# Performance work log

Hardware: AMD Instinct MI355X
Metric: run time of the kernel (lower is better)

The kernel has to match this reference:

```python
import math
import jax, jax.numpy as jnp
from jax import lax

D_MODEL = 1024
BATCH = 4
SEQ = 4096
DEPTH = 4
DEC_BATCH = 32
DEC_SEQ = 64
PAST_LEN = 2048

CHUNK = 64
Q_BLOCK = 128
N_MEM = 256
D_FF = 4096
EPS = 1e-6

SSM_WIDTH = 256
SSM_GROUP = 16
SSM_GROUPS = SSM_WIDTH // SSM_GROUP
SSM_STATE = 64
SSM_DT_MIN = 1e-3
SSM_DT_MAX = 1e-1
ATT_HEADS = 4
ATT_HEAD_DIM = 64
ATT_HALF = ATT_HEAD_DIM // 2
ATT_WIDTH = ATT_HEADS * ATT_HEAD_DIM
CONV_WIDTH = 256
CONV_K = 31
GMLP_WIDTH = 256
GMLP_HEADS = 4
GMLP_HEAD_DIM = GMLP_WIDTH // GMLP_HEADS
GMLP_CHUNK = 128
X_HEADS = 4
X_HEAD_DIM = 128
X_WIDTH = X_HEADS * X_HEAD_DIM

OFF_SSM = 0
OFF_Q = OFF_SSM + SSM_WIDTH
OFF_K = OFF_Q + ATT_WIDTH
OFF_V = OFF_K + ATT_WIDTH
OFF_CONV = OFF_V + ATT_WIDTH
OFF_GMLP = OFF_CONV + 2 * CONV_WIDTH
IN_WIDTH = OFF_GMLP + 2 * GMLP_WIDTH
MIX_WIDTH = SSM_WIDTH + ATT_WIDTH + CONV_WIDTH + GMLP_WIDTH


def rms_norm(x, g):
    xf = x.astype(jnp.float32)
    y = xf * lax.rsqrt(jnp.mean(xf * xf, axis=-1, keepdims=True) + EPS)
    return (y * g.astype(jnp.float32)).astype(x.dtype)


def layer_norm(x, g, b):
    xf = x.astype(jnp.float32)
    mu = jnp.mean(xf, axis=-1, keepdims=True)
    var = jnp.mean(jnp.square(xf - mu), axis=-1, keepdims=True)
    y = (xf - mu) * lax.rsqrt(var + EPS) * g.astype(jnp.float32) + b.astype(jnp.float32)
    return y.astype(x.dtype)


def swiglu_ffn(h, w_gate, w_up, w_down):
    return (jax.nn.silu(h @ w_gate) * (h @ w_up)) @ w_down


def s5_mixer(u, s0_re, s0_im, a_re, a_im, b_re, b_im, c_re, c_im, d, log_dt, w_glu, b_glu):
    f32 = jnp.float32
    bt, t, _ = u.shape
    ug = u.astype(f32).reshape(bt, t, SSM_GROUPS, SSM_GROUP)
    lam = lax.complex(a_re.astype(f32), a_im.astype(f32))
    dt = jnp.exp(log_dt.astype(f32))[:, None]
    a_bar = jnp.exp(lam * dt)
    b_c = lax.complex(b_re.astype(f32), b_im.astype(f32))
    b_bar = ((a_bar - 1.0) / lam)[..., None] * b_c
    bu = jnp.einsum('btgc,gpc->btgp', ug.astype(jnp.complex64), b_bar)
    a_seq = jnp.broadcast_to(a_bar, bu.shape)

    def combine(e1, e2):
        return e1[0] * e2[0], e2[0] * e1[1] + e2[1]

    a_cum, s = lax.associative_scan(combine, (a_seq, bu), axis=1)
    s0 = lax.complex(s0_re.astype(f32), s0_im.astype(f32))
    s = s + a_cum * s0[:, None]
    c_c = lax.complex(c_re.astype(f32), c_im.astype(f32))
    y = jnp.real(jnp.einsum('btgp,gcp->btgc', s, c_c)) + d.astype(f32) * ug
    y = y.reshape(bt, t, SSM_WIDTH)
    g = jax.nn.gelu(y)
    out = g * jax.nn.sigmoid(g @ w_glu.astype(f32) + b_glu.astype(f32))
    s_last = s[:, -1]
    return out.astype(u.dtype), jnp.real(s_last).astype(s0_re.dtype), jnp.imag(s_last).astype(s0_re.dtype)


def alibi_slopes():
    return 2.0 ** (-8.0 * jnp.arange(1, ATT_HEADS + 1, dtype=jnp.float32) / ATT_HEADS)


def diff_attention(q, k, v, q_pos, k_pos, lam, lam_init, g_head):
    f32 = jnp.float32
    bt, tq = q.shape[0], q.shape[1]
    blk = min(tq, Q_BLOCK)
    nblk = tq // blk
    kf = k.astype(f32)
    vf = v.astype(f32)
    k1, k2 = kf[..., :ATT_HALF], kf[..., ATT_HALF:]
    slopes = alibi_slopes()
    k_chunk = k_pos // CHUNK
    scale = ATT_HALF ** -0.5

    def block(args):
        qb, qp = args
        qb = qb.astype(f32) * scale
        dist = jnp.abs(qp[:, None] - k_pos[None, :]).astype(f32)
        visible = k_chunk[None, :] <= (qp // CHUNK)[:, None]
        bias = jnp.where(visible[None], -slopes[:, None, None] * dist[None], -jnp.inf)
        a1 = jax.nn.softmax(jnp.einsum('bqhd,bkhd->bhqk', qb[..., :ATT_HALF], k1) + bias, axis=-1)
        a2 = jax.nn.softmax(jnp.einsum('bqhd,bkhd->bhqk', qb[..., ATT_HALF:], k2) + bias, axis=-1)
        return jnp.einsum('bhqk,bkhd->bqhd', a1 - lam * a2, vf)

    qb = q.reshape(bt, nblk, blk, ATT_HEADS, ATT_HEAD_DIM).transpose(1, 0, 2, 3, 4)
    qpb = q_pos.reshape(nblk, blk)
    o = lax.map(block, (qb, qpb))
    o = o.transpose(1, 0, 2, 3, 4).reshape(bt, tq, ATT_HEADS, ATT_HEAD_DIM)
    o = o * lax.rsqrt(jnp.mean(o * o, axis=-1, keepdims=True) + EPS) * g_head.astype(f32)
    o = o * (1.0 - lam_init)
    return o.reshape(bt, tq, ATT_WIDTH).astype(q.dtype)


def causal_depthwise_conv(z, buf, w, b):
    zp = jnp.concatenate([buf.astype(z.dtype), z], axis=1)
    y = lax.conv_general_dilated(zp, w[:, None, :].astype(z.dtype), window_strides=(1,), padding='VALID',
                                 dimension_numbers=('NWC', 'WIO', 'NWC'), feature_group_count=z.shape[-1])
    return y + b.astype(z.dtype), zp[:, -(CONV_K - 1):]


def conformer_conv(p, buf, w, b, ln_g, ln_b, w_pw):
    z = p[..., :CONV_WIDTH] * jax.nn.sigmoid(p[..., CONV_WIDTH:])
    y, new_buf = causal_depthwise_conv(z, buf, w, b)
    y = jax.nn.silu(layer_norm(y, ln_g, ln_b))
    return y @ w_pw, new_buf


def chunk_spatial_gating(p, ln_g, ln_b, ws, bs):
    bt, t, _ = p.shape
    z = jax.nn.gelu(p)
    u, v = z[..., :GMLP_WIDTH], z[..., GMLP_WIDTH:]
    v = layer_norm(v, ln_g, ln_b)
    L = min(t, GMLP_CHUNK)
    nc = t // L
    mask = jnp.tril(jnp.ones((L, L), dtype=bool))
    w = jnp.where(mask, ws[:, :L, :L], 0.0).astype(v.dtype)
    vc = v.reshape(bt, nc, L, GMLP_HEADS, GMLP_HEAD_DIM)
    mixed = jnp.einsum('hij,bcjhd->bcihd', w, vc) + bs[:, :L].T.astype(v.dtype)[None, None, :, :, None]
    return u * mixed.reshape(bt, t, GMLP_WIDTH), v


def memory_cross_attention(h, mem_k, mem_v, wq, wo):
    f32 = jnp.float32
    bt, t, _ = h.shape
    q = (h @ wq).reshape(bt, t, X_HEADS, X_HEAD_DIM).astype(f32) * (X_HEAD_DIM ** -0.5)
    a = jax.nn.softmax(jnp.einsum('bqhd,bkhd->bhqk', q, mem_k.astype(f32)), axis=-1)
    o = jnp.einsum('bhqk,bkhd->bqhd', a, mem_v.astype(f32)).reshape(bt, t, X_WIDTH)
    return o.astype(h.dtype) @ wo


def encoder_layer(x, prm, lam_init, attn_past, s0_re, s0_im, conv_buf, mem_k, mem_v):
    f32 = jnp.float32
    bt, t, _ = x.shape
    x = x + 0.5 * swiglu_ffn(rms_norm(x, prm['ffn1_norm']), prm['ffn1_w_gate'], prm['ffn1_w_up'], prm['ffn1_w_down'])
    h = rms_norm(x, prm['mix_norm'])
    proj = h @ prm['w_in']
    a_out, s_re, s_im = s5_mixer(proj[..., OFF_SSM:OFF_Q], s0_re, s0_im, prm['ssm_a_re'], prm['ssm_a_im'],
                                 prm['ssm_b_re'], prm['ssm_b_im'], prm['ssm_c_re'], prm['ssm_c_im'],
                                 prm['ssm_d'], prm['ssm_log_dt'], prm['ssm_w_glu'], prm['ssm_b_glu'])
    q = proj[..., OFF_Q:OFF_K].reshape(bt, t, ATT_HEADS, ATT_HEAD_DIM)
    k = proj[..., OFF_K:OFF_V].reshape(bt, t, ATT_HEADS, ATT_HEAD_DIM)
    v = proj[..., OFF_V:OFF_CONV].reshape(bt, t, ATT_HEADS, ATT_HEAD_DIM)
    if attn_past is None:
        past = 0
        k_all, v_all = k, v
    else:
        past = attn_past[0].shape[1]
        k_all = jnp.concatenate([attn_past[0].astype(k.dtype), k], axis=1)
        v_all = jnp.concatenate([attn_past[1].astype(v.dtype), v], axis=1)
    q_pos = past + jnp.arange(t, dtype=jnp.int32)
    k_pos = jnp.arange(past + t, dtype=jnp.int32)
    lam = (jnp.exp(jnp.dot(prm['lq1'].astype(f32), prm['lk1'].astype(f32)))
           - jnp.exp(jnp.dot(prm['lq2'].astype(f32), prm['lk2'].astype(f32))) + lam_init)
    b_out = diff_attention(q, k_all, v_all, q_pos, k_pos, lam, lam_init, prm['dattn_norm'])
    c_out, new_buf = conformer_conv(proj[..., OFF_CONV:OFF_GMLP], conv_buf, prm['conv_w'], prm['conv_b'],
                                    prm['conv_ln_g'], prm['conv_ln_b'], prm['conv_w_pw'])
    d_out, gmlp_v = chunk_spatial_gating(proj[..., OFF_GMLP:IN_WIDTH], prm['gmlp_ln_g'], prm['gmlp_ln_b'],
                                         prm['gmlp_ws'], prm['gmlp_bs'])
    mix = jnp.concatenate([a_out, b_out, c_out.astype(x.dtype), d_out.astype(x.dtype)], axis=-1)
    x = x + mix @ prm['w_out']
    x = x + memory_cross_attention(rms_norm(x, prm['xattn_norm']), mem_k, mem_v, prm['xattn_wq'], prm['xattn_wo'])
    x = x + 0.5 * swiglu_ffn(rms_norm(x, prm['ffn2_norm']), prm['ffn2_w_gate'], prm['ffn2_w_up'], prm['ffn2_w_down'])
    return x, k, v, s_re, s_im, new_buf, gmlp_v


def setup_inputs(seed: int = 0) -> dict:
    key = jax.random.key(seed)
    ks = iter(jax.random.split(key, 80))
    f32 = jnp.float32
    L = DEPTH

    def nrm(shape, scale=1.0):
        return scale * jax.random.normal(next(ks), shape, f32)

    def gain(shape):
        return 1.0 + 0.05 * jax.random.normal(next(ks), shape, f32)

    n_idx = jnp.arange(SSM_STATE, dtype=f32)
    return {
        'x_prompt': nrm((BATCH, SEQ, D_MODEL)),
        'x_sample': nrm((DEC_BATCH, DEC_SEQ, D_MODEL)),
        'mem_prompt': nrm((BATCH, N_MEM, D_MODEL)),
# ... rest of the reference not shown
```

## Files before the change

kernel.hip:

```cpp
#include <hip/hip_runtime.h>
#include <cstdio>
#include <cstdint>

#define GAS __attribute__((address_space(1)))
#define LAS __attribute__((address_space(3)))
typedef unsigned short bf16;
typedef unsigned u32x4 __attribute__((ext_vector_type(4)));
typedef unsigned u32x2 __attribute__((ext_vector_type(2)));
typedef float f32x4 __attribute__((ext_vector_type(4)));
typedef float f32x2 __attribute__((ext_vector_type(2)));
typedef short bf16x8 __attribute__((ext_vector_type(8)));
typedef short s16x4 __attribute__((ext_vector_type(4)));
typedef GAS unsigned gu32;
#define DI __device__ __forceinline__

constexpr int DM = 1024, DEPTH = 4, DFF = 4096, INW = 2048, XW = 512;
constexpr int BP = 4, TP = 4096, BS = 32, TS = 64, PAST = 2048, NMEM = 256;
constexpr int NP = BP * TP, NS = BS * TS, MT = NP + NS;
constexpr float EPS = 1e-6f;
constexpr float LOG2E = 1.4426950408889634f;

constexpr size_t MiB = 1u << 20, KiB = 1024;
constexpr size_t WS_CTL = 0, CTL_ZERO_BYTES = 128 * KiB;
constexpr size_t WS_W = 1 * MiB, LW = 59 * MiB;
constexpr size_t W_GU1 = 0, W_D1 = 16 * MiB, W_IN = 25 * MiB, W_OUT = 29 * MiB, W_Q = 31 * MiB, W_O = 32 * MiB, W_GU2 = 33 * MiB, W_D2 = 49 * MiB, W_SMALL = 58 * MiB;
constexpr int ALD = DFF + 64;
constexpr size_t S_WGLU = 0, S_WPW = 128 * KiB, S_GMLPW = 256 * KiB, S_BBART = 384 * KiB, S_CMT = 448 * KiB, S_AB = 512 * KiB, S_A64 = 520 * KiB, S_A256 = 528 * KiB, S_LAM = 536 * KiB;
constexpr size_t WS_WKV = WS_W + 4 * LW;
constexpr size_t WS_MEMN = WS_WKV + 8 * MiB;
constexpr size_t WS_MK = WS_MEMN + 2 * MiB, WS_MV = WS_MK + 4 * MiB;
constexpr size_t WS_X = WS_MV + 4 * MiB;
constexpr size_t WS_XN = WS_X + 72 * MiB;
constexpr size_t WS_ACT = WS_XN + 36 * MiB;
constexpr size_t WS_P = WS_ACT, WS_MIX = WS_ACT + 72 * MiB, WS_Q = WS_ACT + 108 * MiB, WS_OX = WS_ACT + 126 * MiB;
constexpr size_t WS_SLAB = WS_ACT + 148 * MiB;
constexpr size_t WS_SSME = WS_SLAB + 64 * MiB;
constexpr size_t WS_SSP = WS_SSME + 2 * MiB;
constexpr size_t WS_RSTD = WS_SSP + 21 * MiB;
constexpr size_t WS_END = WS_RSTD + 2 * MiB;

constexpr int CW_TMO = 0, CW_BAR = 4096, CW_CNT = 16384, CW_CNTX = 20480;

constexpr size_t O_YP = 0, O_YS = O_YP + (size_t)NP * DM, O_PK = O_YS + (size_t)NS * DM, O_PV = O_PK + (size_t)DEPTH * NP * 256,
                 O_PSR = O_PV + (size_t)DEPTH * NP * 256, O_PSI = O_PSR + DEPTH * BP * 1024, O_PCV = O_PSI + DEPTH * BP * 1024,
                 O_PMK = O_PCV + DEPTH * BP * 30 * 256, O_PMV = O_PMK + (size_t)DEPTH * BP * NMEM * XW, O_SK = O_PMV + (size_t)DEPTH * BP * NMEM * XW,
                 O_SV = O_SK + (size_t)DEPTH * NS * 256, O_SSR = O_SV + (size_t)DEPTH * NS * 256, O_SSI = O_SSR + DEPTH * BS * 1024,
                 O_SCV = O_SSI + DEPTH * BS * 1024, O_SGV = O_SCV + DEPTH * BS * 30 * 256, O_END = O_SGV + (size_t)DEPTH * NS * 256;

enum { I_XP = 0, I_XS, I_MEM, I_CK, I_CV, I_SRE, I_SIM, I_SCONV, I_CMK, I_CMV, I_F1N, I_F1G, I_F1U, I_F1D, I_MIXN, I_WIN, I_WOUT,
       I_AR, I_AI, I_BR, I_BI, I_CR, I_CI, I_SD, I_LDT, I_WGLU, I_BGLU, I_LQ1, I_LK1, I_LQ2, I_LK2, I_DNORM,
       I_CW, I_CB, I_CLG, I_CLB, I_CPW, I_GLG, I_GLB, I_GWS, I_GBS, I_XN, I_MEMNORM, I_XWQ, I_XWK, I_XWV, I_XWO,
       I_F2N, I_F2G, I_F2U, I_F2D, I_FINAL, N_IN };

constexpr int LDS_BYTES = 163840, LDS_MAIN = 159744, LDSCTL_OFF = LDS_MAIN, LDS_RS = 131072;
constexpr int NWAVES = 8, NTHR = 512;

#define RLX_AGENT __ATOMIC_RELAXED, __HIP_MEMORY_SCOPE_AGENT
#define LDS_WAIT() asm volatile("s_waitcnt lgkmcnt(0)" ::: "memory")
#define VM_WAIT() asm volatile("s_waitcnt vmcnt(0)" ::: "memory")
typedef __bf16 hwbf16x2 __attribute__((ext_vector_type(2)));
DI unsigned pk2(float lo, float hi) { const f32x2 v = {lo, hi}; return __builtin_bit_cast(unsigned, __builtin_convertvector(v, hwbf16x2)); }
DI unsigned f2bf(float f) { return pk2(f, f) & 0xffffu; }
DI float bf2f(unsigned short b) { return __builtin_bit_cast(float, (unsigned)b << 16); }
DI float bflo(unsigned w) { return __builtin_bit_cast(float, w << 16); }
DI float bfhi(unsigned w) { return __builtin_bit_cast(float, w & 0xffff0000u); }
DI float fast_exp2(float x) { return __builtin_amdgcn_exp2f(x); }
DI float fast_rcp(float x) { return __builtin_amdgcn_rcpf(x); }
DI float sigmoidf_(float x) { return fast_rcp(1.f + fast_exp2(-LOG2E * x)); }
DI float siluf_(float x) { return x * sigmoidf_(x); }
DI float gelu_tanh(float x) { const float z = 0.7978845608028654f * (x + 0.044715f * x * x * x); return x * fast_rcp(1.f + fast_exp2(-2.f * LOG2E * z)); }
template <int N> DI void wave_sum_n(float (&v)[N]) {
#pragma unroll
    for (int o = 1; o < 64; o <<= 1) {
        float t[N];
#pragma unroll
        for (int i = 0; i < N; ++i) t[i] = __shfl_xor(v[i], o);
#pragma unroll
        for (int i = 0; i < N; ++i) v[i] += t[i]; }
}
DI float wave_sum(float v) {
#pragma unroll
    for (int o = 1; o < 64; o <<= 1) v += __shfl_xor(v, o);
    return v;
}

#define XB_TMO      128
#define XB_XCNT(j)  (256  + 64 * (j))
#define XB_XSUB(j)  (1280 + 64 * (j))
#define XB_XGEN(j)  (2304 + 64 * (j))
#define XB_TOP      3328
#define XB_TOPGEN   3392
#define XCD_BAR_WORDS 3456
#define XB_SPIN_CAP (1u << 18)
DI unsigned xb_ld(unsigned* p)              { return __hip_atomic_load(p, __ATOMIC_RELAXED, __HIP_MEMORY_SCOPE_AGENT); }
DI unsigned xb_add(unsigned* p, unsigned v) { return __hip_atomic_fetch_add(p, v, __ATOMIC_RELAXED, __HIP_MEMORY_SCOPE_AGENT); }
DI unsigned xb_xcc_id() { return (unsigned)__builtin_amdgcn_s_getreg((3 << 11) | 20) & 0xFu; }
#define XB_SPIN(cond, bar) do { unsigned _sp = 0; while (cond) { __builtin_amdgcn_s_sleep(1); \
    if ((++_sp & 255u) == 0u) { if (xb_ld(&(bar)[XB_TMO])) break; if (_sp > XB_SPIN_CAP) { atomicAdd(&(bar)[XB_TMO], 1u); break; } } } } while (0)
struct XcdBarrier { unsigned* bar; unsigned x; volatile LAS unsigned* st; };
DI XcdBarrier xcd_barrier_post(unsigned* bar, volatile LAS unsigned* st) {
    XcdBarrier b; b.bar = bar; b.x = xb_xcc_id(); b.st = st;
    if (threadIdx.x == 0) (void)xb_add(&bar[XB_XCNT(b.x)], 1u);
    return b;
}
DI void xcd_barrier_complete(unsigned* bar, unsigned x, unsigned& nloc, unsigned& nx, unsigned& rank) {
    const unsigned G = gridDim.x * gridDim.y * gridDim.z;
    unsigned sum, cnt, mine, rk, sp = 0u;
    for (;;) {
        sum = 0u; cnt = 0u; mine = 0u; rk = 0u;
#pragma unroll
        for (unsigned j = 0; j < 16; ++j) { const unsigned c = xb_ld(&bar[XB_XCNT(j)]); sum += c; cnt += (c > 0u) ? 1u : 0u; mine = (j == x) ? c : mine; rk += (j < x && c > 0u) ? 1u : 0u; }
        if (sum == G) break;
        __builtin_amdgcn_s_sleep(1);
        if ((++sp & 255u) == 0u) { if (xb_ld(&bar[XB_TMO])) break; if (sp > XB_SPIN_CAP) { atomicAdd(&bar[XB_TMO], 1u); break; } }
    }
    nloc = mine > 0u ? mine : 1u; nx = cnt > 0u ? cnt : 1u; rank = rk;
}
DI void xcd_barrier(const XcdBarrier& b) {
    asm volatile("s_waitcnt vmcnt(0)" ::: "memory");
    __syncthreads();
    if (threadIdx.x == 0) {
        unsigned* bar = b.bar;
        __builtin_amdgcn_s_waitcnt(0);
        unsigned nloc = b.st[0], nx = b.st[1];
        if (nloc == 0u) { unsigned rk = 0u; xcd_barrier_complete(bar, b.x, nloc, nx, rk); b.st[0] = nloc; b.st[1] = nx; b.st[2] = rk; }
        const unsigned old = xb_add(&bar[XB_XSUB(b.x)], 1u);
        const unsigned gen = old / nloc;
        if (old + 1u == (gen + 1u) * nloc) {
            __builtin_amdgcn_fence(__ATOMIC_RELEASE, "agent");
            asm volatile("s_waitcnt vmcnt(0)" ::: "memory");
            const unsigned og = xb_add(&bar[XB_TOP], 1u);
            const unsigned tg = og / nx;
            if (og + 1u == (tg + 1u) * nx) xb_add(&bar[XB_TOPGEN], 1u);
            else XB_SPIN(xb_ld(&bar[XB_TOPGEN]) == tg, bar);
            __builtin_amdgcn_fence(__ATOMIC_ACQUIRE, "agent");
            xb_add(&bar[XB_XGEN(b.x)], 1u);
            asm volatile("s_waitcnt vmcnt(0)" ::: "memory");
        } else {
            XB_SPIN(xb_ld(&bar[XB_XGEN(b.x)]) == gen, bar);
            __builtin_amdgcn_fence(__ATOMIC_ACQUIRE, "agent");
            asm volatile("s_waitcnt vmcnt(0)" ::: "memory");
        }
    }
    __syncthreads();
}

namespace pg8 {
constexpr int BM = 256, BK = 64, HALF = 128, HTB = HALF * BK * 2, STAGE_BYTES = 8 * HTB;
__host__ __device__ __forceinline__ int lds_byte(int r, int c) { const int st = (r >> 4) * 2 + (c >> 5), rr = r & 15, cc = c & 31, ob = rr * 64 + cc * 2; return st * 1024 + (ob ^ (((ob >> 9) & 1) << 5)); }
__host__ __device__ __forceinline__ void stage_rc(int b, int& R, int& C) { const int st = b / 1024, sb = b % 1024, swz = sb ^ (((sb >> 9) & 1) << 5); R = (st >> 1) * 16 + swz / 64; C = (st & 1) * 32 + (swz % 64) / 2; }
__host__ __device__ __forceinline__ int perm32(int rho) { const int n = rho >> 4, i = rho & 15; return 8 * (i >> 2) + 4 * n + (i & 3); }

struct Unit { const char* a; const char* b; int pm, pn, nt, kind, aux, ui; };

DI void tile_of(int L, int nM, int nN, int& pm, int& pn) {
    const int nwg = nM * nN; int wgid = L; { const int q = nwg / 8, r = nwg % 8, xcd = wgid % 8, off = wgid / 8; wgid = (xcd < r ? xcd * (q + 1) : r * (q + 1) + (xcd - r) * q) + off; }
    const int nig = 8 * nN, gid = wgid / nig, fm = gid * 8, gsz = (nM - fm) < 8 ? (nM - fm) : 8;
    pm = fm + ((wgid % nig) % gsz); pn = (wgid % nig) / gsz;
// ... 431 lines not shown
}
#define MFMA16(a, b, c) __builtin_amdgcn_mfma_f32_16x16x32_bf16((a), (b), (c), 0, 0, 0)
constexpr int CNT_CONV = 0, CNT_GMLP = 1, CNT_ATTN = 2, CNT_SSM2 = 3, CNT_XATTN = 4, CNT_SSM1DONE = 10, CNT_CVT = 11;
DI gu32* cnt_word(const Frame& F, int l, int k) { return F.ctl + CW_CNT + 64 * (l * 16 + k); }
DI int next_unit(const Frame& F, gu32* ctr) {
    __syncthreads();
    if (F.tid == 0) F.MISC[4] = __hip_atomic_fetch_add(ctr, 1u, RLX_AGENT);
    __syncthreads();
    return __builtin_amdgcn_readfirstlane((int)F.MISC[4]);
}
DI unsigned deal_prefetch(const Frame& F, gu32* ctr) { unsigned t = 0u; if (F.tid == 0) t = __hip_atomic_fetch_add(ctr, 1u, RLX_AGENT); return t; }
DI int deal_publish(const Frame& F, unsigned t) {
    __syncthreads();
    if (F.tid == 0) F.MISC[4] = t;
    __syncthreads();
    return __builtin_amdgcn_readfirstlane((int)F.MISC[4]);
}
#define DEAL_LOOP(F, ctr, N, BODY) do { gu32* _c = (ctr); int u = F.bid; while (u < (N)) { const unsigned _t = deal_prefetch(F, _c); BODY; u = deal_publish(F, _t) + F.G; } __syncthreads(); } while (0)
#define DEAL_LOOP_DYN(F, ctr, N, BODY) do { gu32* _c = (ctr); int u = next_unit(F, _c); while (u < (N)) { const unsigned _t = deal_prefetch(F, _c); BODY; u = deal_publish(F, _t); } __syncthreads(); } while (0)
DI void signal_done(const Frame& F, gu32* ctr) { asm volatile("s_waitcnt vmcnt(0)" ::: "memory"); __syncthreads(); if (F.tid == 0) (void)__hip_atomic_fetch_add(ctr, 1u, RLX_AGENT); }
DI void signal_done_release(const Frame& F, gu32* ctr) {
    asm volatile("s_waitcnt vmcnt(0)" ::: "memory"); __syncthreads();
    if (F.tid == 0) { __builtin_amdgcn_fence(__ATOMIC_RELEASE, "agent"); asm volatile("s_waitcnt vmcnt(0)" ::: "memory"); (void)__hip_atomic_fetch_add(ctr, 1u, RLX_AGENT); }
}
DI void wait_done(const Frame& F, gu32* ctr, unsigned need) {
    if (F.tid == 0) { unsigned sp = 0; while (__hip_atomic_load(ctr, RLX_AGENT) < need) { __builtin_amdgcn_s_sleep(2); if (++sp > (1u << 22)) break; }
        __builtin_amdgcn_fence(__ATOMIC_ACQUIRE, "agent"); asm volatile("s_waitcnt vmcnt(0)" ::: "memory"); }
    __syncthreads();
}
DI bf16x8 zero8() { return (bf16x8){0, 0, 0, 0, 0, 0, 0, 0}; }
DI bf16x8 ld8g(const bf16* p) { return __builtin_bit_cast(bf16x8, *(const u32x4*)p); }
DI bf16x8 ld8l(const LAS unsigned char* p) { return *(const LAS bf16x8*)p; }
DI bf16x8 cat44(u32x2 lo, u32x2 hi) { u32x4 w; w.x = lo.x; w.y = lo.y; w.z = hi.x; w.w = hi.y; return __builtin_bit_cast(bf16x8, w); }
DI void lds_barrier() { asm volatile("s_waitcnt lgkmcnt(0)" ::: "memory"); __builtin_amdgcn_s_barrier(); asm volatile("" ::: "memory"); }
constexpr int CV_PER = 2;
static_assert(BT_LAYER % CV_PER == 0 && BT_EARLY % CV_PER == 0, "conversion units");
DI void cvt_unit(const Args& a, const Frame& F, int it0) {
    LAS float* T = (LAS float*)F.lds;
    int n0 = 0, n1 = 0; f32x4 w[16];
    BigDesc d = big_desc(a, it0, n0); big_load(d, F.tid, w);
#pragma unroll 1
    for (int i = 0; i < CV_PER; ++i) {
        big_to_lds(d, F.tid, w, T);
        lds_barrier();
        BigDesc dn = d;
        if (i + 1 < CV_PER) { dn = big_desc(a, it0 + i + 1, n1); big_load(dn, F.tid, w); }
        big_store(d, n0, F.tid, T);
        lds_barrier();
        d = dn; n0 = n1;
    }
}
typedef short v4i16_t __attribute__((ext_vector_type(4)));
DI u32x2 tr4(const LAS unsigned char* p) { return __builtin_bit_cast(u32x2, __builtin_amdgcn_ds_read_tr16_b64_v4i16((LAS v4i16_t*)p)); }
DI bf16x8 packp(f32x4 a, f32x4 b) { return __builtin_bit_cast(bf16x8, pack8(a, b)); }

DI void mm64_loadb(const bf16* WT, int wave, int lane, bf16x8 (&bfr)[2][8]) {
    const int fr = lane & 15, fq = lane >> 4;
#pragma unroll
    for (int ct = 0; ct < 2; ++ct)
#pragma unroll
        for (int ks = 0; ks < 8; ++ks) bfr[ct][ks] = ld8g(WT + (size_t)(32 * wave + 16 * ct + fr) * 256 + 32 * ks + 8 * fq);
}
DI void mm64_compute(const LAS unsigned char* A, int lda_b, const bf16x8 (&bfr)[2][8], int lane, f32x4 (&acc)[4][2]) {
    const int fr = lane & 15, fq = lane >> 4;
#pragma unroll
    for (int rt = 0; rt < 4; ++rt) { acc[rt][0] = (f32x4){0.f, 0.f, 0.f, 0.f}; acc[rt][1] = (f32x4){0.f, 0.f, 0.f, 0.f}; }
// ... 479 lines not shown
    const float i1 = 1.f / l1, i2 = lam / l2;
    float ss = 0.f;
#pragma unroll
    for (int dt = 0; dt < 4; ++dt)
#pragma unroll
        for (int j = 0; j < 4; ++j) { const float o = S.O1[dt][j] * i1 - S.O2[dt][j] * i2; S.O1[dt][j] = o; ss += o * o; }
    ss += __shfl_xor(ss, 16); ss += __shfl_xor(ss, 32);
    const float rs = (1.f - lam_init) / sqrtf(ss * (1.f / 64.f) + EPS);
    bf16* op = MIX + (size_t)(qrow0 + qr + fr) * DM + 256 + h * 64 + 4 * fq;
#pragma unroll
    for (int dt = 0; dt < 4; ++dt) { const f32x4 gn = *(const f32x4*)(a.in[I_DNORM] + l * 64 + 16 * dt + 4 * fq);
        u32x2 w; w.x = pk2(S.O1[dt][0] * rs * gn[0], S.O1[dt][1] * rs * gn[1]); w.y = pk2(S.O1[dt][2] * rs * gn[2], S.O1[dt][3] * rs * gn[3]);
        *(u32x2*)(op + 16 * dt) = w; }
}
constexpr int AT_UNITS = 576;
template <int VAR>
DI void attn_unit(const Args& a, const Frame& F, int l, int unit) {
    if (unit >= 112 && unit < 176) { const int u = unit - 112, b = u >> 1, hp = u & 1;
        attn_segment<VAR>(a, F, l, NP + b * 64, PAST, hp, 33, 32, a.in[I_CK] + (size_t)(l * BS + b) * PAST * 256, a.in[I_CV] + (size_t)(l * BS + b) * PAST * 256, NP + b * 64);
    } else { const int u = unit < 112 ? unit : unit - 64, c = 63 - (u >> 3), b = (u >> 1) & 3, hp = u & 1;
        attn_segment<VAR>(a, F, l, b * TP + c * 64, c * 64, hp, c + 1, 0, nullptr, nullptr, b * TP);
    }
}

constexpr int XA_K = 0, XA_V = 69632;
DI void xattn_unit(const Args& a, const Frame& F, int l, int unit) {
    const bf16* Q = (const bf16*)(a.ws + WS_Q); bf16* OX = (bf16*)(a.ws + WS_OX);
    int lane = F.lane, tid = F.tid; asm volatile("" : "+v"(lane), "+v"(tid));
    const int fr = lane & 15, fq = lane >> 4;
    const bool prompt = unit < 128;
    int b, h, row0, nrg;
    if (prompt) { b = unit >> 5; h = (unit >> 3) & 3; row0 = b * TP + (unit & 7) * 512; nrg = 32; }
    else { const int u = unit - 128; b = u >> 2; h = u & 3; row0 = NP + b * 64; nrg = 4; }
    bf16x8 qfa[4][4];
#pragma unroll
    for (int rr = 0; rr < 4; ++rr) { const int rg = F.wave + rr * NWAVES; const int row = row0 + 16 * (rg < nrg ? rg : 0) + fr;
#pragma unroll
        for (int ks = 0; ks < 4; ++ks) qfa[rr][ks] = ld8g(Q + (size_t)row * XW + h * 128 + 32 * ks + 8 * fq); }
    if (prompt) {
        const bf16* kb = (const bf16*)(a.ws + WS_MK) + ((size_t)l * (BP * NMEM) + b * NMEM) * XW + h * 128; const bf16* vb = (const bf16*)(a.ws + WS_MV) + ((size_t)l * (BP * NMEM) + b * NMEM) * XW + h * 128;
        u32x4 kr[8], vr[8];
#pragma unroll
        for (int i = 0; i < 8; ++i) { const int e = tid + i * NTHR, key = e >> 4, c8 = (e & 15) * 8; kr[i] = *(const u32x4*)(kb + (size_t)key * XW + c8); vr[i] = *(const u32x4*)(vb + (size_t)key * XW + c8); }
#pragma unroll
        for (int i = 0; i < 8; ++i) { const int e = tid + i * NTHR, key = e >> 4, c8 = (e & 15) * 8;
            *(LAS u32x4*)(F.lds + XA_K + key * 272 + c8 * 2) = kr[i]; *(LAS u32x4*)(F.lds + XA_V + key * 288 + c8 * 2) = vr[i]; }
    } else {
        const float* kb = a.in[I_CMK] + ((size_t)(l * BS + b) * NMEM * 4 + h) * 128; const float* vb = a.in[I_CMV] + ((size_t)(l * BS + b) * NMEM * 4 + h) * 128;
#pragma unroll
        for (int hb = 0; hb < 2; ++hb) {
            f32x4 kr[4][2], vr[4][2];
#pragma unroll
            for (int i = 0; i < 4; ++i) { const int e = tid + (hb * 4 + i) * NTHR, key = e >> 4, c8 = (e & 15) * 8; const f32x4* k4 = (const f32x4*)(kb + (size_t)key * 512 + c8); const f32x4* v4 = (const f32x4*)(vb + (size_t)key * 512 + c8);
                kr[i][0] = k4[0]; kr[i][1] = k4[1]; vr[i][0] = v4[0]; vr[i][1] = v4[1]; }
#pragma unroll
            for (int i = 0; i < 4; ++i) { const int e = tid + (hb * 4 + i) * NTHR, key = e >> 4, c8 = (e & 15) * 8;
                *(LAS u32x4*)(F.lds + XA_K + key * 272 + c8 * 2) = pack8(kr[i][0], kr[i][1]); *(LAS u32x4*)(F.lds + XA_V + key * 288 + c8 * 2) = pack8(vr[i][0], vr[i][1]); }
        }
    }
    __syncthreads();
#pragma unroll
    for (int pr = 0; pr < 2; ++pr) {
        const int rgA = F.wave + (2 * pr) * NWAVES, rgB = rgA + NWAVES; if (rgA >= nrg) break;
        const bool hasB = rgB < nrg;
        const int rowA = row0 + 16 * rgA + fr, rowB = row0 + 16 * (hasB ? rgB : rgA) + fr;
        float mA = -1e30f, lA = 0.f, mB = -1e30f, lB = 0.f;
        f32x4 OA[8], OB[8];
#pragma unroll
        for (int dt = 0; dt < 8; ++dt) { OA[dt] = (f32x4){0.f, 0.f, 0.f, 0.f}; OB[dt] = (f32x4){0.f, 0.f, 0.f, 0.f}; }
#pragma unroll 1
        for (int s8 = 0; s8 < 8; ++s8) {
            f32x4 a0 = (f32x4){0.f, 0.f, 0.f, 0.f}, a1 = a0, b0 = a0, b1 = a0;
#pragma unroll
            for (int ks = 0; ks < 4; ++ks) { const LAS unsigned char* kr = F.lds + XA_K + (32 * s8 + fr) * 272 + (32 * ks + 8 * fq) * 2;
                const bf16x8 k0 = ld8l(kr), k1 = ld8l(kr + 16 * 272);
                a0 = MFMA16(k0, qfa[2 * pr][ks], a0); a1 = MFMA16(k1, qfa[2 * pr][ks], a1); b0 = MFMA16(k0, qfa[2 * pr + 1][ks], b0); b1 = MFMA16(k1, qfa[2 * pr + 1][ks], b1); }
            float mxA = fmaxf(fmaxf(fmaxf(a0[0], a0[1]), fmaxf(a0[2], a0[3])), fmaxf(fmaxf(a1[0], a1[1]), fmaxf(a1[2], a1[3])));
            float mxB = fmaxf(fmaxf(fmaxf(b0[0], b0[1]), fmaxf(b0[2], b0[3])), fmaxf(fmaxf(b1[0], b1[1]), fmaxf(b1[2], b1[3])));
            mxA = fmaxf(mxA, __shfl_xor(mxA, 16)); mxB = fmaxf(mxB, __shfl_xor(mxB, 16)); mxA = fmaxf(mxA, __shfl_xor(mxA, 32)); mxB = fmaxf(mxB, __shfl_xor(mxB, 32));
            const float mnA = fmaxf(mA, mxA), alA = fast_exp2(mA - mnA), mnB = fmaxf(mB, mxB), alB = fast_exp2(mB - mnB); mA = mnA; mB = mnB;
            float psA = 0.f, psB = 0.f;
#pragma unroll
            for (int j = 0; j < 4; ++j) { a0[j] = fast_exp2(a0[j] - mnA); a1[j] = fast_exp2(a1[j] - mnA); psA += a0[j] + a1[j]; b0[j] = fast_exp2(b0[j] - mnB); b1[j] = fast_exp2(b1[j] - mnB); psB += b0[j] + b1[j]; }
            lA = lA * alA + psA; lB = lB * alB + psB;
            const bf16x8 pfA = packp(a0, a1), pfB = packp(b0, b1);
#pragma unroll
            for (int dt = 0; dt < 8; ++dt) { const LAS unsigned char* vr = F.lds + XA_V + (32 * s8 + 4 * fq + (fr >> 2)) * 288 + (16 * dt + 4 * (fr & 3)) * 2;
                const bf16x8 vt = cat44(tr4(vr), tr4(vr + 16 * 288));
                OA[dt] = MFMA16(vt, pfA, OA[dt] * alA); OB[dt] = MFMA16(vt, pfB, OB[dt] * alB); }
        }
        lA += __shfl_xor(lA, 16); lA += __shfl_xor(lA, 32); lB += __shfl_xor(lB, 16); lB += __shfl_xor(lB, 32);
        const float invA = 1.f / lA, invB = 1.f / lB;
        bf16* opA = OX + (size_t)rowA * XW + h * 128 + 4 * fq; bf16* opB = OX + (size_t)rowB * XW + h * 128 + 4 * fq;
#pragma unroll
        for (int dt = 0; dt < 8; ++dt) { const f32x4 o = OA[dt]; u32x2 w; w.x = pk2(o[0] * invA, o[1] * invA); w.y = pk2(o[2] * invA, o[3] * invA); *(u32x2*)(opA + 16 * dt) = w; }
        if (hasB) {
#pragma unroll
            for (int dt = 0; dt < 8; ++dt) { const f32x4 o = OB[dt]; u32x2 w; w.x = pk2(o[0] * invB, o[1] * invB); w.y = pk2(o[2] * invB, o[3] * invB); *(u32x2*)(opB + 16 * dt) = w; }
        }
    }
}
constexpr int PH_PER_LAYER = 15, PH_FINAL = 1 + DEPTH * PH_PER_LAYER, N_PHASES = PH_FINAL + 1;
#ifndef PHMASK
#define PHMASK 0xFFFF
#endif
#define PH_ON(k) (((PHMASK) >> (k)) & 1)
#ifndef PROBE_PMODE
#define PROBE_PMODE 0
#endif
#ifndef REPMASK
#define REPMASK 0
#endif
#define REPS(k) ((((REPMASK) >> (k)) & 1) ? 2 : 1)
#define REPBAR(k) do { if (rep + 1 < REPS(k)) xcd_barrier(bar); } while (0)
#ifndef MK_MULTI
#define MK_MULTI 0
#endif

DI void launder(Frame& F) { asm volatile("" : "+v"(F.tid), "+v"(F.lane)); asm volatile("" : "+s"(F.wave), "+s"(F.bid)); }
#define LAUNDER() do { launder(F); GAS unsigned char* _g = (GAS unsigned char*)ws; asm volatile("" : "+s"(_g)); ws = (unsigned char*)_g; } while (0)
__global__ void __launch_bounds__(NTHR, 2) fwd(Args args) {
    extern __shared__ __attribute__((aligned(16))) unsigned char lds_raw[];
    Frame F;
    F.lds = (LAS unsigned char*)lds_raw;
    F.MISC = (volatile LAS unsigned*)(F.lds + LDSCTL_OFF);
    F.tid = threadIdx.x; F.lane = F.tid & 63; F.wave = __builtin_amdgcn_readfirstlane(F.tid >> 6);
    F.G = gridDim.x; F.bid = blockIdx.x;
    F.ctl = (gu32*)(args.ws + WS_CTL);
    if (F.tid < 64) F.MISC[F.tid] = 0u;
    __syncthreads();
    XcdBarrier bar; bar.bar = (unsigned*)(F.ctl + CW_BAR); bar.x = 0; bar.st = nullptr;
    if (!MK_MULTI) bar = xcd_barrier_post((unsigned*)(F.ctl + CW_BAR), F.MISC + 8);
// ... 3 lines not shown
    unsigned char* ws = args.ws;
#define X ((float*)(ws + WS_X))
#define RSITE(k) ((float*)(ws + WS_RSTD) + (size_t)(k) * MT)
#define PSITE(k) ((float*)(ws + WS_SSP) + (size_t)(k) * MT * 16)
#define RS_LDS ((const LAS float*)(F.lds + LDS_RS))

    if (PH_ON(0) && IN(0)) for (int rep = 0; rep < REPS(0); ++rep) { LAUNDER(); prologue_weights(args, F, rep ? PROBE_PMODE : 0); if (rep == 0 || PROBE_PMODE == 0) { prologue_tables(args, F); memnorm_phase(args, F); } REPBAR(0); }
    SEAM(0);

    for (int l = 0; l < DEPTH; ++l) {
        const int pb = 1 + l * PH_PER_LAYER;
#define wl (ws + WS_W + (size_t)l * LW)
        if (PH_ON(1) && IN(pb + 0)) for (int rep = 0; rep < REPS(1); ++rep) { LAUNDER(); if (l == 0) norm_phase<1>(args, F, 0, 0.f, RSITE(0), nullptr); else norm_phase<0>(args, F, rep ? 0 : 8, 0.5f, RSITE(4 * l), PSITE(4 * l)); REPBAR(1); }
        SEAM(pb + 0);
        if (PH_ON(2) && IN(pb + 1)) for (int rep = 0; rep < REPS(2); ++rep) { LAUNDER(); pg8::Sched S{(const char*)(ws + WS_X), (const char*)(wl + W_GU1), DM, DM, MT / 256, 2 * DFF / 256, DM / 64, F.G, F.bid, nullptr, nullptr, 0, 0, 0, 0, 0};
            fill_rs_table(F, S, RSITE(4 * l)); EpiSwiGLU E{(bf16*)(ws + WS_ACT), RS_LDS}; pg8::gemm_phase<EpiSwiGLU, true>(F.lds, S, E, F.tid); REPBAR(2); }
        SEAM(pb + 1);
        if (PH_ON(3) && IN(pb + 2)) for (int rep = 0; rep < (REPS(3) > REPS(16) ? REPS(3) : REPS(16)); ++rep) { LAUNDER(); pg8::Sched S{(const char*)(ws + WS_ACT), (const char*)(wl + W_D1), ALD, ALD, NP / 256, DM / 256, DFF / 64, F.G, F.bid,
                                       (const char*)(ws + WS_ACT) + (size_t)NP * ALD * 2, (const char*)(wl + W_D1), NP / 256, (rep && REPS(20) > 1) ? 0 : NS / 256, DM / 256, 8, DFF / 64 / 8};
            EpiResid E{ws, rep ? 0.f : 0.5f, rep ? 16 : 4 * l + 1}; pg8::gemm_phase<EpiResid, true>(F.lds, S, E, F.tid); do { if (rep == 0 && (REPMASK & 0xF0008)) xcd_barrier(bar); } while (0); }
        SEAM(pb + 2);
        if (PH_ON(1) && IN(pb + 3)) for (int rep = 0; rep < REPS(1); ++rep) { LAUNDER(); norm_phase<0>(args, F, rep ? 0 : 8, 0.5f, RSITE(4 * l + 1), PSITE(4 * l + 1)); REPBAR(1); }
        SEAM(pb + 3);
#define WIN_EPI EpiWin E{(bf16*)(ws + WS_P), args.out + O_PK + (size_t)l * NP * 256, args.out + O_PV + (size_t)l * NP * 256, args.out + O_SK + (size_t)l * NS * 256, args.out + O_SV + (size_t)l * NS * 256, \
                     args.out + O_PMK + (size_t)l * BP * NMEM * XW, args.out + O_PMV + (size_t)l * BP * NMEM * XW, \
                     (bf16*)(ws + WS_MK) + (size_t)l * BP * NMEM * XW, (bf16*)(ws + WS_MV) + (size_t)l * BP * NMEM * XW, RS_LDS}
        if (PH_ON(4) && IN(pb + 4)) for (int rep = 0; rep < REPS(4); ++rep) { LAUNDER(); pg8::Sched S{(const char*)(ws + WS_X), (const char*)(wl + W_IN), DM, DM, MT / 256, INW / 256 - 1, DM / 64, F.G, F.bid, nullptr, nullptr, 0, 0, 0, 0, 0, 0};
            WIN_EPI; fill_rs_table(F, S, RSITE(4 * l + 1)); pg8::gemm_phase<EpiWin, true>(F.lds, S, E, F.tid); REPBAR(4); }
        SEAM(pb + 4);
        if (IN(pb + 5)) {
            if (PH_ON(4)) { LAUNDER(); pg8::Sched S{(const char*)(ws + WS_X), (const char*)(wl + W_IN), DM, DM, MT / 256, 1, DM / 64, F.G, F.G - 1 - F.bid,
                                       (const char*)(ws + WS_MEMN), (const char*)(ws + WS_WKV) + (size_t)l * 1024 * DM * 2, 0, 4, 4, 1, DM / 64, INW / 256 - 1};
                WIN_EPI; fill_rs_table(F, S, RSITE(4 * l + 1)); pg8::gemm_phase<EpiWin, true>(F.lds, S, E, F.tid); }
            const unsigned at_nx = (unsigned)__builtin_amdgcn_readfirstlane((int)F.MISC[9]), at_rk = (unsigned)__builtin_amdgcn_readfirstlane((int)F.MISC[10]); gu32* at_ctr = F.ctl + CW_CNTX + 64 * (l * 16 + (int)at_rk);
            const unsigned at_t0 = deal_prefetch(F, at_ctr);
            LAUNDER(); if (PH_ON(5)) ssm_pass1(args, F, l);
            signal_done_release(F, cnt_word(F, l, CNT_SSM1DONE));
#ifndef ATTN_VAR
#define ATTN_VAR 0
#endif
            if (ATTN_VAR) { LAUNDER(); DEAL_LOOP(F, cnt_word(F, l, CNT_ATTN + 5), AT_UNITS, attn_unit<ATTN_VAR>(args, F, l, u)); xcd_barrier(bar); }
            { LAUNDER(); const int nj = (AT_UNITS - (int)at_rk + (int)at_nx - 1) / (int)at_nx;
              int j = deal_publish(F, at_t0);
              while (j < nj) { const unsigned _t = deal_prefetch(F, at_ctr); attn_unit<0>(args, F, l, j * (int)at_nx + (int)at_rk); j = deal_publish(F, _t); }
              __syncthreads(); }
            wait_done(F, cnt_word(F, l, CNT_SSM1DONE), (unsigned)F.G);
            for (int rep = 0; rep < REPS(9); ++rep) { LAUNDER();
                if (PH_ON(9)) DEAL_LOOP_DYN(F, cnt_word(F, l, CNT_SSM2 + 5 * rep), 288, ssm_pass2_unit(args, F, l, u));
                REPBAR(9); }
            for (int rep = 0; rep < REPS(6); ++rep) { LAUNDER();
                if (PH_ON(6)) DEAL_LOOP_DYN(F, cnt_word(F, l, CNT_CONV + 5 * rep), 288, conv_unit(args, F, l, u));
                REPBAR(6); }
            for (int rep = 0; rep < REPS(7); ++rep) { LAUNDER();
                if (PH_ON(7)) DEAL_LOOP_DYN(F, cnt_word(F, l, CNT_GMLP + 5 * rep), 160, gmlp_unit(args, F, l, u));
                REPBAR(7); }
            { LAUNDER(); const int cv0 = BT_EARLY + l * BT_LAYER, cvn = ((l + 1 < DEPTH ? BT_LAYER : BT_LAYER - BT_EARLY)) / CV_PER;
              DEAL_LOOP_DYN(F, cnt_word(F, l, CNT_CVT), cvn, cvt_unit(args, F, cv0 + u * CV_PER)); }
        }
        SEAM(pb + 5);
        if (PH_ON(3) && IN(pb + 7)) for (int rep = 0; rep < (REPS(3) > REPS(17) ? REPS(3) : REPS(17)); ++rep) { LAUNDER(); pg8::Sched S{(const char*)(ws + WS_MIX), (const char*)(wl + W_OUT), DM, DM, NP / 256, DM / 256, DM / 64, F.G, F.bid,
                                       (const char*)(ws + WS_MIX) + (size_t)NP * DM * 2, (const char*)(wl + W_OUT), NP / 256, (rep && REPS(20) > 1) ? 0 : NS / 256, DM / 256, 4, DM / 64 / 4};
            EpiResid E{ws, rep ? 0.f : 1.f, rep ? 16 : 4 * l + 2}; pg8::gemm_phase<EpiResid, true>(F.lds, S, E, F.tid); do { if (rep == 0 && (REPMASK & 0xF0008)) xcd_barrier(bar); } while (0); }
        SEAM(pb + 7);
        if (PH_ON(1) && IN(pb + 8)) for (int rep = 0; rep < REPS(1); ++rep) { LAUNDER(); norm_phase<0>(args, F, rep ? 0 : 4, 1.f, RSITE(4 * l + 2), PSITE(4 * l + 2)); REPBAR(1); }
        SEAM(pb + 8);
        if (PH_ON(10) && IN(pb + 9)) for (int rep = 0; rep < REPS(10); ++rep) { LAUNDER(); pg8::Sched S{(const char*)(ws + WS_X), (const char*)(wl + W_Q), DM, DM, MT / 256, XW / 256, DM / 64, F.G, F.bid, nullptr, nullptr, 0, 0, 0, 0, 0};
            fill_rs_table(F, S, RSITE(4 * l + 2)); EpiQ E{(bf16*)(ws + WS_Q), RS_LDS}; pg8::gemm_phase<EpiQ, true>(F.lds, S, E, F.tid); REPBAR(10); }
        SEAM(pb + 9);
        if (PH_ON(11) && IN(pb + 10)) for (int rep = 0; rep < REPS(11); ++rep) { LAUNDER(); DEAL_LOOP(F, cnt_word(F, l, CNT_XATTN + 5 * rep), 256, xattn_unit(args, F, l, u)); REPBAR(11); }
        SEAM(pb + 10);
        if (PH_ON(3) && IN(pb + 11)) for (int rep = 0; rep < (REPS(3) > REPS(18) ? REPS(3) : REPS(18)); ++rep) { LAUNDER(); pg8::Sched S{(const char*)(ws + WS_OX), (const char*)(wl + W_O), XW, XW, NP / 256, DM / 256, XW / 64, F.G, F.bid,
                                        (const char*)(ws + WS_OX) + (size_t)NP * XW * 2, (const char*)(wl + W_O), NP / 256, (rep && REPS(20) > 1) ? 0 : NS / 256, DM / 256, 2, XW / 64 / 2};
            EpiResid E{ws, rep ? 0.f : 1.f, rep ? 16 : 4 * l + 3}; pg8::gemm_phase<EpiResid, true>(F.lds, S, E, F.tid); do { if (rep == 0 && (REPMASK & 0xF0008)) xcd_barrier(bar); } while (0); }
        SEAM(pb + 11);
        if (PH_ON(1) && IN(pb + 12)) for (int rep = 0; rep < REPS(1); ++rep) { LAUNDER(); norm_phase<0>(args, F, rep ? 0 : 2, 1.f, RSITE(4 * l + 3), PSITE(4 * l + 3)); REPBAR(1); }
        SEAM(pb + 12);
        if (PH_ON(2) && IN(pb + 13)) for (int rep = 0; rep < REPS(2); ++rep) { LAUNDER(); pg8::Sched S{(const char*)(ws + WS_X), (const char*)(wl + W_GU2), DM, DM, MT / 256, 2 * DFF / 256, DM / 64, F.G, F.bid, nullptr, nullptr, 0, 0, 0, 0, 0};
            fill_rs_table(F, S, RSITE(4 * l + 3)); EpiSwiGLU E{(bf16*)(ws + WS_ACT), RS_LDS}; pg8::gemm_phase<EpiSwiGLU, true>(F.lds, S, E, F.tid); REPBAR(2); }
// ... 42 lines not shown
```

Measured before the change: 5.466 ms.

## Rewrite cross-attention unit as single-pass softmax and revert XCD-local attention dealing

The cross-attention unit now processes one 16-row group at a time. It computes all 256 memory scores up front, takes a single max with v_max3, then exponentiates and accumulates P·V without online rescaling. The next row group's Q fragments are prefetched while the current one runs. Separately, the per-XCD rank-based work dealing for attention units is replaced by the generic global DEAL_LOOP, and the rank output of the XCD barrier setup is dropped. The rescale work goes away, but the single-pass scheme holds more score registers, handles one row group per pass instead of two, and loses the XCD-locality of work distribution.

```diff
diff --git a/kernel.hip b/kernel.hip
--- a/kernel.hip
+++ b/kernel.hip
@@ -39,7 +39,7 @@
 constexpr size_t WS_RSTD = WS_SSP + 21 * MiB;
 constexpr size_t WS_END = WS_RSTD + 2 * MiB;
 
-constexpr int CW_TMO = 0, CW_BAR = 4096, CW_CNT = 16384, CW_CNTX = 20480;
+constexpr int CW_TMO = 0, CW_BAR = 4096, CW_CNT = 16384;
 
 constexpr size_t O_YP = 0, O_YS = O_YP + (size_t)NP * DM, O_PK = O_YS + (size_t)NS * DM, O_PV = O_PK + (size_t)DEPTH * NP * 256,
                  O_PSR = O_PV + (size_t)DEPTH * NP * 256, O_PSI = O_PSR + DEPTH * BP * 1024, O_PCV = O_PSI + DEPTH * BP * 1024,
@@ -103,18 +103,18 @@
     if (threadIdx.x == 0) (void)xb_add(&bar[XB_XCNT(b.x)], 1u);
     return b;
 }
-DI void xcd_barrier_complete(unsigned* bar, unsigned x, unsigned& nloc, unsigned& nx, unsigned& rank) {
+DI void xcd_barrier_complete(unsigned* bar, unsigned x, unsigned& nloc, unsigned& nx) {
     const unsigned G = gridDim.x * gridDim.y * gridDim.z;
-    unsigned sum, cnt, mine, rk, sp = 0u;
+    unsigned sum, cnt, mine, sp = 0u;
     for (;;) {
-        sum = 0u; cnt = 0u; mine = 0u; rk = 0u;
-#pragma unroll
-        for (unsigned j = 0; j < 16; ++j) { const unsigned c = xb_ld(&bar[XB_XCNT(j)]); sum += c; cnt += (c > 0u) ? 1u : 0u; mine = (j == x) ? c : mine; rk += (j < x && c > 0u) ? 1u : 0u; }
+        sum = 0u; cnt = 0u; mine = 0u;
+#pragma unroll
+        for (unsigned j = 0; j < 16; ++j) { const unsigned c = xb_ld(&bar[XB_XCNT(j)]); sum += c; cnt += (c > 0u) ? 1u : 0u; mine = (j == x) ? c : mine; }
         if (sum == G) break;
         __builtin_amdgcn_s_sleep(1);
         if ((++sp & 255u) == 0u) { if (xb_ld(&bar[XB_TMO])) break; if (sp > XB_SPIN_CAP) { atomicAdd(&bar[XB_TMO], 1u); break; } }
     }
-    nloc = mine > 0u ? mine : 1u; nx = cnt > 0u ? cnt : 1u; rank = rk;
+    nloc = mine > 0u ? mine : 1u; nx = cnt > 0u ? cnt : 1u;
 }
 DI void xcd_barrier(const XcdBarrier& b) {
     asm volatile("s_waitcnt vmcnt(0)" ::: "memory");
@@ -123,7 +123,7 @@
         unsigned* bar = b.bar;
         __builtin_amdgcn_s_waitcnt(0);
         unsigned nloc = b.st[0], nx = b.st[1];
-        if (nloc == 0u) { unsigned rk = 0u; xcd_barrier_complete(bar, b.x, nloc, nx, rk); b.st[0] = nloc; b.st[1] = nx; b.st[2] = rk; }
+        if (nloc == 0u) { xcd_barrier_complete(bar, b.x, nloc, nx); b.st[0] = nloc; b.st[1] = nx; }
         const unsigned old = xb_add(&bar[XB_XSUB(b.x)], 1u);
         const unsigned gen = old / nloc;
         if (old + 1u == (gen + 1u) * nloc) {
@@ -621,6 +621,7 @@
 DI bf16x8 ld8g(const bf16* p) { return __builtin_bit_cast(bf16x8, *(const u32x4*)p); }
 DI bf16x8 ld8l(const LAS unsigned char* p) { return *(const LAS bf16x8*)p; }
 DI bf16x8 cat44(u32x2 lo, u32x2 hi) { u32x4 w; w.x = lo.x; w.y = lo.y; w.z = hi.x; w.w = hi.y; return __builtin_bit_cast(bf16x8, w); }
+DI float max3f(float a, float b, float c) { float r; asm("v_max3_f32 %0, %1, %2, %3" : "=v"(r) : "v"(a), "v"(b), "v"(c)); return r; }
 DI void lds_barrier() { asm volatile("s_waitcnt lgkmcnt(0)" ::: "memory"); __builtin_amdgcn_s_barrier(); asm volatile("" ::: "memory"); }
 constexpr int CV_PER = 2;
 static_assert(BT_LAYER % CV_PER == 0 && BT_EARLY % CV_PER == 0, "conversion units");
@@ -1166,11 +1167,10 @@
     int b, h, row0, nrg;
     if (prompt) { b = unit >> 5; h = (unit >> 3) & 3; row0 = b * TP + (unit & 7) * 512; nrg = 32; }
     else { const int u = unit - 128; b = u >> 2; h = u & 3; row0 = NP + b * 64; nrg = 4; }
-    bf16x8 qfa[4][4];
-#pragma unroll
-    for (int rr = 0; rr < 4; ++rr) { const int rg = F.wave + rr * NWAVES; const int row = row0 + 16 * (rg < nrg ? rg : 0) + fr;
-#pragma unroll
-        for (int ks = 0; ks < 4; ++ks) qfa[rr][ks] = ld8g(Q + (size_t)row * XW + h * 128 + 32 * ks + 8 * fq); }
+    bf16x8 qc[4];
+    { const int rg = F.wave; const int row = row0 + 16 * (rg < nrg ? rg : 0) + fr;
+#pragma unroll
+      for (int ks = 0; ks < 4; ++ks) qc[ks] = ld8g(Q + (size_t)row * XW + h * 128 + 32 * ks + 8 * fq); }
     if (prompt) {
         const bf16* kb = (const bf16*)(a.ws + WS_MK) + ((size_t)l * (BP * NMEM) + b * NMEM) * XW + h * 128; const bf16* vb = (const bf16*)(a.ws + WS_MV) + ((size_t)l * (BP * NMEM) + b * NMEM) * XW + h * 128;
         u32x4 kr[8], vr[8];
@@ -1193,45 +1193,52 @@
         }
     }
     __syncthreads();
-#pragma unroll
-    for (int pr = 0; pr < 2; ++pr) {
-        const int rgA = F.wave + (2 * pr) * NWAVES, rgB = rgA + NWAVES; if (rgA >= nrg) break;
-        const bool hasB = rgB < nrg;
-        const int rowA = row0 + 16 * rgA + fr, rowB = row0 + 16 * (hasB ? rgB : rgA) + fr;
-        float mA = -1e30f, lA = 0.f, mB = -1e30f, lB = 0.f;
-        f32x4 OA[8], OB[8];
-#pragma unroll
-        for (int dt = 0; dt < 8; ++dt) { OA[dt] = (f32x4){0.f, 0.f, 0.f, 0.f}; OB[dt] = (f32x4){0.f, 0.f, 0.f, 0.f}; }
 #pragma unroll 1
+    for (int rr = 0; rr < 4; ++rr) {
+        const int rg = F.wave + rr * NWAVES; if (rg >= nrg) break;
+        const int row = row0 + 16 * rg + fr;
+        bf16x8 qn[4];
+        { const int rgn = rg + NWAVES; const int rown = row0 + 16 * (rgn < nrg ? rgn : rg) + fr;
+#pragma unroll
+          for (int ks = 0; ks < 4; ++ks) qn[ks] = ld8g(Q + (size_t)rown * XW + h * 128 + 32 * ks + 8 * fq); }
+        f32x4 sc[16];
+#pragma unroll
+        for (int k4 = 0; k4 < 4; ++k4) {
+#pragma unroll
+            for (int i = 0; i < 4; ++i) sc[4 * k4 + i] = (f32x4){0.f, 0.f, 0.f, 0.f};
+#pragma unroll
+            for (int ks = 0; ks < 4; ++ks)
+#pragma unroll
+                for (int i = 0; i < 4; ++i) { const int kb = 4 * k4 + i; sc[kb] = MFMA16(ld8l(F.lds + XA_K + (16 * kb + fr) * 272 + (32 * ks + 8 * fq) * 2), qc[ks], sc[kb]); }
+        }
+        float mx = max3f(sc[0][0], sc[0][1], sc[0][2]); mx = max3f(mx, sc[0][3], sc[0][3]);
+#pragma unroll
+        for (int kb = 1; kb < 16; ++kb) { mx = max3f(mx, sc[kb][0], sc[kb][1]); mx = max3f(mx, sc[kb][2], sc[kb][3]); }
+        mx = fmaxf(mx, __shfl_xor(mx, 16)); mx = fmaxf(mx, __shfl_xor(mx, 32));
+        f32x4 acc4 = (f32x4){0.f, 0.f, 0.f, 0.f};
+        bf16x8 pf[8];
+        f32x4 O[8];
+#pragma unroll
+        for (int dt = 0; dt < 8; ++dt) O[dt] = (f32x4){0.f, 0.f, 0.f, 0.f};
+#pragma unroll
         for (int s8 = 0; s8 < 8; ++s8) {
-            f32x4 a0 = (f32x4){0.f, 0.f, 0.f, 0.f}, a1 = a0, b0 = a0, b1 = a0;
-#pragma unroll
-            for (int ks = 0; ks < 4; ++ks) { const LAS unsigned char* kr = F.lds + XA_K + (32 * s8 + fr) * 272 + (32 * ks + 8 * fq) * 2;
-                const bf16x8 k0 = ld8l(kr), k1 = ld8l(kr + 16 * 272);
-                a0 = MFMA16(k0, qfa[2 * pr][ks], a0); a1 = MFMA16(k1, qfa[2 * pr][ks], a1); b0 = MFMA16(k0, qfa[2 * pr + 1][ks], b0); b1 = MFMA16(k1, qfa[2 * pr + 1][ks], b1); }
-            float mxA = fmaxf(fmaxf(fmaxf(a0[0], a0[1]), fmaxf(a0[2], a0[3])), fmaxf(fmaxf(a1[0], a1[1]), fmaxf(a1[2], a1[3])));
-            float mxB = fmaxf(fmaxf(fmaxf(b0[0], b0[1]), fmaxf(b0[2], b0[3])), fmaxf(fmaxf(b1[0], b1[1]), fmaxf(b1[2], b1[3])));
-            mxA = fmaxf(mxA, __shfl_xor(mxA, 16)); mxB = fmaxf(mxB, __shfl_xor(mxB, 16)); mxA = fmaxf(mxA, __shfl_xor(mxA, 32)); mxB = fmaxf(mxB, __shfl_xor(mxB, 32));
-            const float mnA = fmaxf(mA, mxA), alA = fast_exp2(mA - mnA), mnB = fmaxf(mB, mxB), alB = fast_exp2(mB - mnB); mA = mnA; mB = mnB;
-            float psA = 0.f, psB = 0.f;
-#pragma unroll
-            for (int j = 0; j < 4; ++j) { a0[j] = fast_exp2(a0[j] - mnA); a1[j] = fast_exp2(a1[j] - mnA); psA += a0[j] + a1[j]; b0[j] = fast_exp2(b0[j] - mnB); b1[j] = fast_exp2(b1[j] - mnB); psB += b0[j] + b1[j]; }
-            lA = lA * alA + psA; lB = lB * alB + psB;
-            const bf16x8 pfA = packp(a0, a1), pfB = packp(b0, b1);
+            f32x4 e0 = sc[2 * s8] - mx, e1 = sc[2 * s8 + 1] - mx;
+#pragma unroll
+            for (int j = 0; j < 4; ++j) { e0[j] = fast_exp2(e0[j]); e1[j] = fast_exp2(e1[j]); }
+            acc4 = acc4 + e0; acc4 = acc4 + e1;
+            pf[s8] = packp(e0, e1);
 #pragma unroll
             for (int dt = 0; dt < 8; ++dt) { const LAS unsigned char* vr = F.lds + XA_V + (32 * s8 + 4 * fq + (fr >> 2)) * 288 + (16 * dt + 4 * (fr & 3)) * 2;
-                const bf16x8 vt = cat44(tr4(vr), tr4(vr + 16 * 288));
-                OA[dt] = MFMA16(vt, pfA, OA[dt] * alA); OB[dt] = MFMA16(vt, pfB, OB[dt] * alB); }
-        }
-        lA += __shfl_xor(lA, 16); lA += __shfl_xor(lA, 32); lB += __shfl_xor(lB, 16); lB += __shfl_xor(lB, 32);
-        const float invA = 1.f / lA, invB = 1.f / lB;
-        bf16* opA = OX + (size_t)rowA * XW + h * 128 + 4 * fq; bf16* opB = OX + (size_t)rowB * XW + h * 128 + 4 * fq;
-#pragma unroll
-        for (int dt = 0; dt < 8; ++dt) { const f32x4 o = OA[dt]; u32x2 w; w.x = pk2(o[0] * invA, o[1] * invA); w.y = pk2(o[2] * invA, o[3] * invA); *(u32x2*)(opA + 16 * dt) = w; }
-        if (hasB) {
-#pragma unroll
-            for (int dt = 0; dt < 8; ++dt) { const f32x4 o = OB[dt]; u32x2 w; w.x = pk2(o[0] * invB, o[1] * invB); w.y = pk2(o[2] * invB, o[3] * invB); *(u32x2*)(opB + 16 * dt) = w; }
-        }
+                O[dt] = MFMA16(cat44(tr4(vr), tr4(vr + 16 * 288)), pf[s8], O[dt]); }
+        }
+        float ls = (acc4[0] + acc4[1]) + (acc4[2] + acc4[3]);
+        ls += __shfl_xor(ls, 16); ls += __shfl_xor(ls, 32);
+        const float inv = 1.f / ls;
+        bf16* op = OX + (size_t)row * XW + h * 128 + 4 * fq;
+#pragma unroll
+        for (int dt = 0; dt < 8; ++dt) { const f32x4 o = O[dt] * inv; u32x2 w; w.x = pk2(o[0], o[1]); w.y = pk2(o[2], o[3]); *(u32x2*)(op + 16 * dt) = w; }
+#pragma unroll
+        for (int ks = 0; ks < 4; ++ks) qc[ks] = qn[ks];
     }
 }
 constexpr int PH_PER_LAYER = 15, PH_FINAL = 1 + DEPTH * PH_PER_LAYER, N_PHASES = PH_FINAL + 1;
@@ -1301,18 +1308,15 @@
             if (PH_ON(4)) { LAUNDER(); pg8::Sched S{(const char*)(ws + WS_X), (const char*)(wl + W_IN), DM, DM, MT / 256, 1, DM / 64, F.G, F.G - 1 - F.bid,
                                        (const char*)(ws + WS_MEMN), (const char*)(ws + WS_WKV) + (size_t)l * 1024 * DM * 2, 0, 4, 4, 1, DM / 64, INW / 256 - 1};
                 WIN_EPI; fill_rs_table(F, S, RSITE(4 * l + 1)); pg8::gemm_phase<EpiWin, true>(F.lds, S, E, F.tid); }
-            const unsigned at_nx = (unsigned)__builtin_amdgcn_readfirstlane((int)F.MISC[9]), at_rk = (unsigned)__builtin_amdgcn_readfirstlane((int)F.MISC[10]); gu32* at_ctr = F.ctl + CW_CNTX + 64 * (l * 16 + (int)at_rk);
-            const unsigned at_t0 = deal_prefetch(F, at_ctr);
             LAUNDER(); if (PH_ON(5)) ssm_pass1(args, F, l);
             signal_done_release(F, cnt_word(F, l, CNT_SSM1DONE));
 #ifndef ATTN_VAR
 #define ATTN_VAR 0
 #endif
             if (ATTN_VAR) { LAUNDER(); DEAL_LOOP(F, cnt_word(F, l, CNT_ATTN + 5), AT_UNITS, attn_unit<ATTN_VAR>(args, F, l, u)); xcd_barrier(bar); }
-            { LAUNDER(); const int nj = (AT_UNITS - (int)at_rk + (int)at_nx - 1) / (int)at_nx;
-              int j = deal_publish(F, at_t0);
-              while (j < nj) { const unsigned _t = deal_prefetch(F, at_ctr); attn_unit<0>(args, F, l, j * (int)at_nx + (int)at_rk); j = deal_publish(F, _t); }
-              __syncthreads(); }
+            for (int rep = 0; rep < REPS(8); ++rep) { LAUNDER();
+                if (PH_ON(8)) DEAL_LOOP(F, cnt_word(F, l, CNT_ATTN + 5 * rep), AT_UNITS, attn_unit<0>(args, F, l, u));
+                REPBAR(8); }
             wait_done(F, cnt_word(F, l, CNT_SSM1DONE), (unsigned)F.G);
             for (int rep = 0; rep < REPS(9); ++rep) { LAUNDER();
                 if (PH_ON(9)) DEAL_LOOP_DYN(F, cnt_word(F, l, CNT_SSM2 + 5 * rep), 288, ssm_pass2_unit(args, F, l, u));
```

Result: no change. 5.372 ms (median of 2 runs) (-1.7%).
